# Kernel optimization log

Measured on AMD Instinct MI355X. Metric: run time of the kernel, lower is better.

The kernel has to match this reference:

```python
import math
import jax, jax.numpy as jnp
from jax import lax
import numpy as np

D_MODEL = 1024
BATCH = 4
SEQ = 8192
DEPTH = 2

N_MEM = 256
D_HYENA = 256
RW_HEADS = 6
RW_HEAD_DIM = 64
D_RWKV = RW_HEADS * RW_HEAD_DIM
GDN_HEADS = 6
GDN_HEAD_DIM = 64
D_GDN = GDN_HEADS * GDN_HEAD_DIM
D_MIX = D_HYENA + D_RWKV + D_GDN
HY_SHORT = 3
HY_BANDS = 16
HY_EMB = 1 + 2 * HY_BANDS
HY_FFN = 64
HY_FAST_DECAY = 0.3
HY_SLOW_DECAY = 1.5
HY_TARGET = 1e-2
RW_LORA_W = 64
RW_LORA_A = 64
RW_LORA_G = 128
RW_DECAY_SCALE = 0.606531
RW_GN_EPS = 64e-5
GDN_SHORT = 3
GDN_CHUNK = 64
XA_HEADS = 4
XA_HEAD_DIM = D_MODEL // XA_HEADS
D_FF = 2816
NORM_EPS = 1e-6
HY_COLS = 3 * D_HYENA
RW_COLS = 3 * D_RWKV + 2 * RW_LORA_W + 2 * RW_LORA_A + RW_LORA_G
GDN_COLS = 4 * D_GDN + 4 * GDN_HEADS
IN_COLS = HY_COLS + RW_COLS + GDN_COLS


def _split(t, sizes):
    return jnp.split(t, np.cumsum(sizes)[:-1].tolist(), axis=-1)


def rmsnorm(x, g, eps=NORM_EPS):
    xf = x.astype(jnp.float32)
    y = xf * lax.rsqrt(jnp.mean(xf * xf, axis=-1, keepdims=True) + eps)
    return (y * g.astype(jnp.float32)).astype(x.dtype)


def l2norm_heads(t, heads, eps=1e-6):
    B_, L, D = t.shape
    th = t.reshape(B_, L, heads, D // heads)
    th = th * lax.rsqrt(jnp.sum(th * th, axis=-1, keepdims=True) + eps)
    return th.reshape(B_, L, D)


def swiglu(x, w1, w3, w2):
    return (jax.nn.silu(x @ w1) * (x @ w3)) @ w2


def depthwise_conv(u, w):
    K = w.shape[0]
    return lax.conv_general_dilated(u, w[:, None, :].astype(u.dtype), window_strides=(1,),
                                    padding=[(K // 2, K // 2)],
                                    dimension_numbers=("NWC", "WIO", "NWC"),
                                    feature_group_count=u.shape[-1])


def token_shift(u, mu_prev, mu_next):
    prev = jnp.pad(u, ((0, 0), (1, 0), (0, 0)))[:, :-1]
    nxt = jnp.pad(u, ((0, 0), (0, 1), (0, 0)))[:, 1:]
    return u + mu_prev * (prev - u) + mu_next * (nxt - u)


def hyena_positional_features(L):
    t = jnp.linspace(0.0, 1.0, L, dtype=jnp.float32)[:, None]
    ang = 2.0 * math.pi * jnp.arange(L, dtype=jnp.float32)[:, None] / L
    bands = jnp.linspace(1e-4, HY_BANDS - 1, HY_BANDS, dtype=jnp.float32)[None, :]
    z = jnp.concatenate([t, jnp.cos(bands * ang), -jnp.sin(bands * ang)], axis=-1)
    return z, t


def hyena_filter(z, t, freq, w1, b1, w2, b2, w3, decay):
    f32 = jnp.float32
    freq = freq.astype(f32)
    h = jnp.sin(freq * (z @ w1.astype(f32) + b1.astype(f32)))
    h = jnp.sin(freq * (h @ w2.astype(f32) + b2.astype(f32)))
    h = (h @ w3.astype(f32)) * jnp.exp(-t * decay.astype(f32))
    h_fwd, h_bwd = h[:, :D_HYENA], h[:, D_HYENA:]
    kern = jnp.concatenate([h_fwd, jnp.zeros_like(h_fwd[:1]), h_bwd[:0:-1]], axis=0)
    return kern / jnp.sum(jnp.abs(kern), axis=0, keepdims=True)


def two_sided_long_conv(u, kern):
    L = u.shape[1]
    uf = jnp.fft.rfft(u.astype(jnp.float32), n=2 * L, axis=1)
    kf = jnp.fft.rfft(kern, n=2 * L, axis=0)
    return jnp.fft.irfft(uf * kf[None], n=2 * L, axis=1)[:, :L]


def hyena_mixer(p, kern, conv_w, conv_b, bias):
    p = depthwise_conv(p, conv_w) + conv_b
    x0, x1, v = _split(p, (D_HYENA, D_HYENA, D_HYENA))
    u = x1 * v
    y = two_sided_long_conv(u, kern).astype(u.dtype) + bias * u
    return x0 * y


def rwkv7_scan(r, w, k, v, a, b, reverse):
    B_, L, D = r.shape

    def to_heads(t):
        return t.reshape(B_, L, RW_HEADS, RW_HEAD_DIM).transpose(1, 0, 2, 3)

    def step(S, inp):
        r_t, w_t, k_t, v_t, a_t, b_t = inp
        sa = jnp.einsum("bhij,bhj->bhi", S, a_t)
        S = S * w_t[:, :, None, :] + sa[..., None] * b_t[:, :, None, :] + v_t[..., None] * k_t[:, :, None, :]
        return S, jnp.einsum("bhij,bhj->bhi", S, r_t)

    S0 = jnp.zeros((B_, RW_HEADS, RW_HEAD_DIM, RW_HEAD_DIM), jnp.float32)
    _, ys = lax.scan(step, S0, tuple(to_heads(t) for t in (r, w, k, v, a, b)), reverse=reverse)
    return ys.transpose(1, 0, 2, 3).reshape(B_, L, D)


def head_groupnorm(y, w, b, heads, eps):
    B_, L, D = y.shape
    yh = y.reshape(B_, L, heads, D // heads)
    mu = jnp.mean(yh, axis=-1, keepdims=True)
    var = jnp.mean(jnp.square(yh - mu), axis=-1, keepdims=True)
    return ((yh - mu) * lax.rsqrt(var + eps)).reshape(B_, L, D) * w + b


def rwkv7_mixer(p, mu_prev, mu_next, w_lora, w0, a_lora, a0, g_lora, k_k, k_a, r_k, gn_w, gn_b):
    f32 = jnp.float32
    p = token_shift(p, mu_prev, mu_next).astype(f32)
    r, k, v, lw_f, lw_b, la_f, la_b, lg = _split(
        p, (D_RWKV, D_RWKV, D_RWKV, RW_LORA_W, RW_LORA_W, RW_LORA_A, RW_LORA_A, RW_LORA_G))
    gate = jax.nn.sigmoid(lg) @ g_lora.astype(f32)
    kk = l2norm_heads(k * k_k, RW_HEADS)
    y = 0.0
    for d, (lw, la, rev) in enumerate(((lw_f, la_f, False), (lw_b, la_b, True))):
        log_w = -RW_DECAY_SCALE * jax.nn.sigmoid(w0[d] + jnp.tanh(lw) @ w_lora[d].astype(f32))
        a = jax.nn.sigmoid(a0[d] + la @ a_lora[d].astype(f32))
        k_d = k * (1.0 + (a - 1.0) * k_a)
        y = y + rwkv7_scan(r, jnp.exp(log_w), k_d, v, -kk, kk * a, rev)
    y = head_groupnorm(y, gn_w, gn_b, RW_HEADS, RW_GN_EPS)
    B_, L, _ = r.shape
    bonus = jnp.sum((r * k * r_k).reshape(B_, L, RW_HEADS, RW_HEAD_DIM), axis=-1, keepdims=True)
    y = y + (bonus * v.reshape(B_, L, RW_HEADS, RW_HEAD_DIM)).reshape(B_, L, D_RWKV)
    return y * gate


def chunk_gated_delta(q, k, v, g, beta):
    B_, L, H, N = q.shape
    C = GDN_CHUNK
    n = L // C

    def chunks(t):
        return t.reshape(B_, n, C, H, -1).transpose(0, 3, 1, 2, 4)

    def chunks_s(t):
        return t.reshape(B_, n, C, H).transpose(0, 3, 1, 2)

    qc, kc, vc = chunks(q), chunks(k), chunks(v)
    gc = jnp.cumsum(chunks_s(g), axis=-1)
    bc = chunks_s(beta)
    idx = jnp.arange(C)
    causal = idx[:, None] >= idx[None, :]
    decay = jnp.exp(jnp.where(causal, gc[..., :, None] - gc[..., None, :], -jnp.inf))
    kb = kc * bc[..., None]
    lower = jnp.einsum("bhncd,bhnsd->bhncs", kb, kc) * decay
    rhs = jnp.concatenate([vc * bc[..., None], kb * jnp.exp(gc)[..., None]], axis=-1)
    sol = lax.linalg.triangular_solve(lower, rhs, left_side=True, lower=True, unit_diagonal=True)
    u_c, w_c = sol[..., :N], sol[..., N:]
    attn = jnp.einsum("bhncd,bhnsd->bhncs", qc, kc) * decay
    q_dec = qc * jnp.exp(gc)[..., None]
    g_last = gc[..., -1]
    k_end = kc * jnp.exp(g_last[..., None] - gc)[..., None]

    def step(S, inp):
        u_i, w_i, attn_i, q_i, k_i, gl = inp
        v_new = u_i - jnp.einsum("bhcd,bhde->bhce", w_i, S)
        o_i = jnp.einsum("bhcd,bhde->bhce", q_i, S) + jnp.einsum("bhcs,bhse->bhce", attn_i, v_new)
        S = S * jnp.exp(gl)[..., None, None] + jnp.einsum("bhcd,bhce->bhde", k_i, v_new)
        return S, o_i

    xs = tuple(jnp.moveaxis(t, 2, 0) for t in (u_c, w_c, attn, q_dec, k_end, g_last))
    S0 = jnp.zeros((B_, H, N, N), jnp.float32)
    _, o = lax.scan(step, S0, xs)
    return o.transpose(1, 0, 3, 2, 4).reshape(B_, L, H, N)


def gdn_mixer(p, conv_w, a_log, dt_bias, norm_w):
    f32 = jnp.float32
    qkv, zg, a_f, a_b, b_f, b_b = _split(
        p, (3 * D_GDN, D_GDN, GDN_HEADS, GDN_HEADS, GDN_HEADS, GDN_HEADS))
    qkv = jax.nn.silu(depthwise_conv(qkv, conv_w)).astype(f32)
    q, k, v = _split(qkv, (D_GDN, D_GDN, D_GDN))
    B_, L, _ = q.shape
    q = l2norm_heads(q, GDN_HEADS) * (GDN_HEAD_DIM ** -0.5)
    k = l2norm_heads(k, GDN_HEADS)
    hd = lambda t: t.reshape(B_, L, GDN_HEADS, GDN_HEAD_DIM)
    q, k, v = hd(q), hd(k), hd(v)
    o = 0.0
    for d, (ag, bg, rev) in enumerate(((a_f, b_f, False), (a_b, b_b, True))):
        g = -jnp.exp(a_log[d].astype(f32)) * jax.nn.softplus(ag.astype(f32) + dt_bias[d])
        beta = jax.nn.sigmoid(bg.astype(f32))
        if rev:
            o_d = chunk_gated_delta(q[:, ::-1], k[:, ::-1], v[:, ::-1], g[:, ::-1], beta[:, ::-1])[:, ::-1]
        else:
            o_d = chunk_gated_delta(q, k, v, g, beta)
        o = o + o_d
    o = o * lax.rsqrt(jnp.mean(o * o, axis=-1, keepdims=True) + NORM_EPS) * norm_w
    o = o * jax.nn.silu(hd(zg.astype(f32)))
    return o.reshape(B_, L, D_GDN)


def memory_cross_attention(h, mem_n, wq, wk, wv, wo):
    B_, L, _ = h.shape
    M = mem_n.shape[1]
    q = (h @ wq).reshape(B_, L, XA_HEADS, XA_HEAD_DIM)
    k = (mem_n @ wk).reshape(B_, M, XA_HEADS, XA_HEAD_DIM)
    v = (mem_n @ wv).reshape(B_, M, XA_HEADS, XA_HEAD_DIM)
    s = jnp.einsum("blhd,bmhd->bhlm", q, k).astype(jnp.float32) * (XA_HEAD_DIM ** -0.5)
    pr = jax.nn.softmax(s, axis=-1).astype(v.dtype)
    o = jnp.einsum("bhlm,bmhd->blhd", pr, v).reshape(B_, L, D_MODEL)
    return o @ wo


def setup_inputs(seed: int = 0) -> dict:
    key = jax.random.key(seed)
    ks = iter(jax.random.split(key, 96))
    f32 = jnp.float32

    def nrm(shape, scale):
        return scale * jax.random.normal(next(ks), shape, f32)

    def gain(shape):
        return 1.0 + 0.05 * jax.random.normal(next(ks), shape, f32)

    def unif(shape, lo, hi):
# ... rest of the reference not shown
```

## Files before the change

kernel.hip:

```cpp
#include <hip/hip_runtime.h>
#include <hip/hip_bf16.h>
#include <hip/hip_cooperative_groups.h>
#include <cstdio>
namespace cg = cooperative_groups;

typedef unsigned short u16;
using bf16x8 = __attribute__((ext_vector_type(8))) short;
using f32x4 = __attribute__((ext_vector_type(4))) float;

#define DEVI __device__ __forceinline__

constexpr int T_ = 32768, L_ = 8192, NB_ = 4, DM = 1024, DFF = 2816, INC = 3864, INCP = 4096;
constexpr int NTHR = 512, NWV = NTHR / 64;

constexpr size_t OFF_WA = 0;
constexpr size_t OFF_WB = OFF_WA + 11534336;
constexpr size_t OFF_WKV = OFF_WB + 5767168;
constexpr size_t OFF_MEMN = OFF_WKV + 8388608;
constexpr size_t OFF_KM = OFF_MEMN + 2097152;
constexpr size_t OFF_VT = OFF_KM + 4194304;
constexpr size_t OFF_RK = OFF_VT + 4194304;
constexpr size_t OFF_UB = OFF_RK + 16777216;
constexpr size_t OFF_YC = OFF_UB + 20971520;
constexpr size_t OFF_HN = OFF_YC + 16777216;
// ... 30 lines not shown
DEVI float bflo(unsigned v) { return __uint_as_float(v << 16); }
DEVI float bfhi(unsigned v) { return __uint_as_float(v & 0xffff0000u); }
DEVI unsigned pack2(float a, float b) { return cvtpk(a, b); }
DEVI float sigm(float x) { return frcp(1.f + __expf(-x)); }
DEVI float siluf(float x) { return x * frcp(1.f + __expf(-x)); }

DEVI void unpack8(uint4 v, float* f) {
  f[0] = bflo(v.x); f[1] = bfhi(v.x); f[2] = bflo(v.y); f[3] = bfhi(v.y);
  f[4] = bflo(v.z); f[5] = bfhi(v.z); f[6] = bflo(v.w); f[7] = bfhi(v.w);
}
DEVI uint4 pack8(const float* f) {
  uint4 v; v.x = pack2(f[0], f[1]); v.y = pack2(f[2], f[3]); v.z = pack2(f[4], f[5]); v.w = pack2(f[6], f[7]);
  return v;
}

template <int CTRL> DEVI float dppf(float x) {
  return __int_as_float(__builtin_amdgcn_update_dpp(0, __float_as_int(x), CTRL, 0xf, 0xf, true));
}
DEVI float allsum16(float x) {
  x += dppf<0xB1>(x);
  x += dppf<0x4E>(x);
  x += dppf<0x141>(x);
  x += dppf<0x140>(x);
  return x;
}
DEVI float allsum8(float x) {
  x += dppf<0xB1>(x);
  x += dppf<0x4E>(x);
  x += dppf<0x141>(x);
  return x;
}
DEVI int otid() { int t = threadIdx.x; asm volatile("" : "+v"(t)); return t; }
template <class Tp> DEVI const Tp* opq(const Tp* p) { asm volatile("" : "+v"(p)); return p; }
typedef float f32x2 __attribute__((ext_vector_type(2)));
DEVI float dot4(float s0, float s1, float s2, float s3, const float4& k) {
  f32x2 t = f32x2{s0, s1} * f32x2{k.x, k.y};
  t = __builtin_elementwise_fma(f32x2{s2, s3}, f32x2{k.z, k.w}, t);
  return t.x + t.y;
}
DEVI float wavesum(float x) {
  for (int o = 32; o > 0; o >>= 1) x += __shfl_xor(x, o, 64);
  return x;
}

DEVI void convert_phase(const float* __restrict__ W0, const float* __restrict__ W1, int K, int N, int Npad,
                              u16* __restrict__ Wt, char* smem, int bid, int nb) {
  float* tile = (float*)smem;
  const int tid = otid();
  const int kt = K / 64;
  const int ntiles = (Npad / 64) * kt;
  const int NW = W1 ? N / 2 : N;
  for (int t = bid; t < ntiles; t += nb) {
    const int n0 = (t / kt) * 64, k0 = (t % kt) * 64;
#pragma unroll 4
    for (int i = 0; i < 64 / NWV; ++i) {
      int kk = i * NWV + (tid >> 6), nn = tid & 63, R = n0 + nn;
      float v = 0.f;
      if (R < N) {
        if (W1) {
          int g = R >> 5, wi = R & 31;
          const float* src = (wi < 16) ? W0 : W1;
          v = src[(size_t)(k0 + kk) * NW + g * 16 + (wi & 15)];
        } else {
          v = W0[(size_t)(k0 + kk) * NW + R];
        }
      }
      tile[kk * 65 + nn] = v;
    }
    __syncthreads();
#pragma unroll 4
    for (int i = 0; i < 64 / NWV; ++i) {
      int nn = i * NWV + (tid >> 6), kk = tid & 63;
      Wt[(size_t)(n0 + nn) * K + k0 + kk] = f2bf(tile[kk * 65 + nn]);
    }
    __syncthreads();
  }
}

template <bool OUT_F32>
DEVI void rmsnorm_phase(const float* __restrict__ x, const float* __restrict__ g, void* outp, int rows, int bid,
                              int nb) {
  const int tid_ = otid();
  const int lane = tid_ & 63, wv = tid_ >> 6;
  const bool sliced = (rows == T_ && nb == 256);
  const int r0_ = sliced ? ((bid & 7) * 4096 + (bid >> 3) * 128 + wv) : (bid * NWV + wv);
  const int rend_ = sliced ? ((bid & 7) * 4096 + (bid >> 3) * 128 + 128) : rows;
  const int rstep_ = sliced ? NWV : nb * NWV;
  for (int r = r0_; r < rend_; r += rstep_) {
    const float* xr = x + (size_t)r * DM;
    float4 v[4];
    float ss = 0.f;
#pragma unroll
    for (int i = 0; i < 4; ++i) {
      v[i] = *(const float4*)(xr + i * 256 + lane * 4);
      ss += v[i].x * v[i].x + v[i].y * v[i].y + v[i].z * v[i].z + v[i].w * v[i].w;
    }
    ss = wavesum(ss);
    const float sc = rsqrtf(ss * (1.f / DM) + 1e-6f);
#pragma unroll
    for (int i = 0; i < 4; ++i) {
      float4 gg = *(const float4*)(g + i * 256 + lane * 4);
      float a = v[i].x * sc * gg.x, b = v[i].y * sc * gg.y, c = v[i].z * sc * gg.z, d = v[i].w * sc * gg.w;
      if (OUT_F32) {
        *(float4*)((float*)outp + (size_t)r * DM + i * 256 + lane * 4) = make_float4(a, b, c, d);
      } else {
        uint2 o; o.x = pack2(a, b); o.y = pack2(c, d);
        *(uint2*)((u16*)outp + (size_t)r * DM + i * 256 + lane * 4) = o;
      }
    }
  }
}

namespace pg8 {
#define PG8_LAS __attribute__((address_space(3)))
typedef unsigned u32x4 __attribute__((ext_vector_type(4)));
constexpr int BM = 256, BK = 64, HALF = 128, HTB = HALF * BK * 2, NXCD = 8, WGM = 8;
DEVI int lds_byte(int r, int c) { const int st = (r >> 4) * 2 + (c >> 5), rr = r & 15, cc = c & 31, ob = rr * 64 + cc * 2; return st * 1024 + (ob ^ (((ob >> 9) & 1) << 5)); }
DEVI void stage_rc(int b, int& R, int& C) { const int st = b / 1024, sb = b % 1024, swz = sb ^ (((sb >> 9) & 1) << 5); R = (st >> 1) * 16 + swz / 64; C = (st & 1) * 32 + (swz % 64) / 2; }
DEVI int perm32(int rho) { const int n = rho >> 4, i = rho & 15; return 8 * (i >> 2) + 4 * n + (i & 3); }
struct Unit { int pm, pn; };
struct Gemm { const u16* A; const u16* Bt; int M, N, K; };
struct StaticOrder {
  int nM, nN, nwg, G, c;
  DEVI void init(int M, int N, int G_, int c_) { nM = M / BM; nN = N / BM; nwg = nM * nN; G = G_; c = c_; }
  DEVI bool next(int i, Unit& u) const {
    const long L = (long)i * G + c; if (L >= nwg) return false;
    int wgid = (int)L; { const int q = nwg / NXCD, r = nwg % NXCD, xcd = wgid % NXCD, off = wgid / NXCD; wgid = (xcd < r ? xcd * (q + 1) : r * (q + 1) + (xcd - r) * q) + off; }
    const int nig = WGM * nN, gid = wgid / nig, fm = gid * WGM, gsz = (nM - fm) < WGM ? (nM - fm) : WGM;
    u.pm = fm + ((wgid % nig) % gsz); u.pn = (wgid % nig) / gsz; return true;
  }
};
DEVI unsigned cvt_pk_bf16(float lo, float hi) { return cvtpk(lo, hi); }

struct EpiBf16 {
  static constexpr bool PERM = true;
  u16* O; int ldc; int N;
  DEVI void operator()(const f32x4 (&acc)[2][2][4][2], const Unit& u, int wr, int wc, int fr, int fq) const {
    const int row0 = u.pm * BM + wr * 64 + fr, col0 = u.pn * BM + wc * 32 + 8 * fq;
#pragma unroll
    for (int ai = 0; ai < 2; ++ai)
#pragma unroll
      for (int m = 0; m < 4; ++m) {
        u16* rowp = O + (size_t)(row0 + ai * HALF + m * 16) * ldc + col0;
#pragma unroll
        for (int bj = 0; bj < 2; ++bj) {
          const f32x4 v0 = acc[ai][bj][m][0], v1 = acc[ai][bj][m][1];
          u32x4 w; w.x = cvt_pk_bf16(v0[0], v0[1]); w.y = cvt_pk_bf16(v0[2], v0[3]); w.z = cvt_pk_bf16(v1[0], v1[1]); w.w = cvt_pk_bf16(v1[2], v1[3]);
          if (col0 + bj * HALF < N) *(u32x4*)(rowp + bj * HALF) = w;
        }
      }
  }
};
struct EpiSwiglu {
  static constexpr bool PERM = false;
  u16* U; int ldu;
  DEVI void operator()(const f32x4 (&acc)[2][2][4][2], const Unit& u, int wr, int wc, int fr, int fq) const {
    const int row0 = u.pm * BM + wr * 64 + fr;
#pragma unroll
    for (int ai = 0; ai < 2; ++ai)
#pragma unroll
      for (int m = 0; m < 4; ++m) {
        u16* rowp = U + (size_t)(row0 + ai * HALF + m * 16) * ldu;
#pragma unroll
        for (int bj = 0; bj < 2; ++bj) {
          const int g32 = (u.pn * BM + bj * HALF + wc * 32) >> 5;
          const f32x4 a = acc[ai][bj][m][0], b = acc[ai][bj][m][1];
          uint2 w;
          w.x = cvt_pk_bf16(siluf(a[0]) * b[0], siluf(a[1]) * b[1]);
          w.y = cvt_pk_bf16(siluf(a[2]) * b[2], siluf(a[3]) * b[3]);
          *(uint2*)(rowp + g32 * 16 + 4 * fq) = w;
        }
// ... 469 lines not shown
  float kv[8], kkn[8];
#pragma unroll
  for (int e = 0; e < 8; ++e) { kv[e] = 0.f; kkn[e] = 0.f; }
  float yacc = 0.f;

  struct RwOps { float4 ka, kb, ra, rb; float vi; float2 sc; };
  struct RwUpd { float4 da, db, ba, bb, wa, wb; };
  auto scan_seg = [&](const float* cb, int seg) {
    auto ldops = [&](int s) {
      RwOps r;
      const float* o = cb + 2048 + s * 64 + j8;
      r.ka = *(const float4*)(o); r.kb = *(const float4*)(o + 4);
      r.ra = *(const float4*)(o - 2048); r.rb = *(const float4*)(o - 2048 + 4);
      r.vi = cb[10240 + s * 64 + rowi];
      r.sc = *(const float2*)(cb + 12288 + s * 2);
      return r;
    };
    auto ldupd = [&](int s) {
      RwUpd r;
      const float* o = cb + 2048 + s * 64 + j8;
      r.da = *(const float4*)(o + 2048); r.db = *(const float4*)(o + 2048 + 4);
      r.ba = *(const float4*)(o + 4096); r.bb = *(const float4*)(o + 4096 + 4);
      r.wa = *(const float4*)(o + 6144); r.wb = *(const float4*)(o + 6144 + 4);
      return r;
    };
    RwOps cur = ldops(seg * 8);
#pragma unroll
    for (int i_ = 0; i_ < 8; ++i_) {
      const int s = seg * 8 + i_;
      const RwUpd up = ldupd(s);
      const RwOps nxt = ldops(seg * 8 + ((i_ + 1) & 7));
      float dA = dot8(S, cur.ka, cur.kb);
      float dB = dot8(S, cur.ra, cur.rb);
      const f32x2 vi2 = f32x2{cur.vi, cur.vi};
      const f32x2 A0 = __builtin_elementwise_fma(S[0], f32x2{up.wa.x, up.wa.y}, vi2 * f32x2{up.da.x, up.da.y});
      const f32x2 A1 = __builtin_elementwise_fma(S[1], f32x2{up.wa.z, up.wa.w}, vi2 * f32x2{up.da.z, up.da.w});
      const f32x2 A2 = __builtin_elementwise_fma(S[2], f32x2{up.wb.x, up.wb.y}, vi2 * f32x2{up.db.x, up.db.y});
      const f32x2 A3 = __builtin_elementwise_fma(S[3], f32x2{up.wb.z, up.wb.w}, vi2 * f32x2{up.db.z, up.db.w});
      const float sa = allsum8(dA);
      dB = allsum8(dB);
      const float y = dB + sa * cur.sc.x + cur.vi * cur.sc.y;
      const f32x2 sa2 = f32x2{sa, sa};
      S[0] = __builtin_elementwise_fma(sa2, f32x2{up.ba.x, up.ba.y}, A0);
      S[1] = __builtin_elementwise_fma(sa2, f32x2{up.ba.z, up.ba.w}, A1);
      S[2] = __builtin_elementwise_fma(sa2, f32x2{up.bb.x, up.bb.y}, A2);
      S[3] = __builtin_elementwise_fma(sa2, f32x2{up.bb.z, up.bb.w}, A3);
      yacc = (e8 == i_) ? y : yacc;
      cur = nxt;
    }
    s_y[(seg * 8 + e8) * 32 + pw * 8 + row8] = yacc;
  };

  constexpr int NC = L_ / 32;
  if (cons) {
    for (int c = 0; c <= NC; ++c) {
      const float* cb = s_buf + ((c + 1) & 1) * BUFF;
      const bool cact = c >= 1;
      if (cact) scan_seg(cb, 0);
      __syncthreads();
      if (cact) scan_seg(cb, 1);
      __syncthreads();
      if (cact) scan_seg(cb, 2);
      __syncthreads();
    if (cact) {
        scan_seg(cb, 3);
        const int t2 = lane >> 1, hf = lane & 1;
        const float4 o4 = *(const float4*)(s_y + t2 * 32 + pw * 8 + hf * 4);
        const int ts = (c - 1) * 32 + t2;
        const int t = d ? (L_ - 1 - ts) : ts;
        uint2 o; o.x = pack2(o4.x, o4.y); o.y = pack2(o4.z, o4.w);
        *(uint2*)(Yd + ((size_t)(b * L_ + t)) * 384 + h * 64 + rg2 * 32 + pw * 8 + hf * 4) = o;
      }
    __syncthreads();
    }
  } else {
    const float* mp_ = s_mu + jg * 8;
    const float* mn_ = s_mu + 320 + jg * 8;
    for (int c = 0; c <= NC; ++c) {
      float* pb = s_buf + (c & 1) * BUFF;
      const bool pact = c < NC;
      const bool pnext = c + 1 < NC;
      const int tn_ = (c + 1) * 32 + tl;
      const int tnx = d ? (L_ - 1 - tn_) : tn_;
      if (pact) {
        float rr[8], lw[8], la[8];
        shift8(q[9], q[10], q[11], mp_ + 192, mn_ + 192, lw);
        shift8(q[12], q[13], q[14], mp_ + 256, mn_ + 256, la);
        shift8(q[0], q[1], q[2], mp_, mn_, rr);
#pragma unroll
        for (int e = 0; e < 8; ++e) lw[e] = 1.f - 2.f * frcp(1.f + __expf(2.f * lw[e]));
        *(uint4*)(s_lw + tl * 72 + jg * 8) = pack8(lw);
        *(uint4*)(s_la + tl * 72 + jg * 8) = pack8(la);
        st8f(pb + tl * 64 + jg * 8, rr);
      }
      if (pnext) {
#pragma unroll
        for (int dt = 0; dt < 3; ++dt) {
          q[9 + dt] = ldrow8(P, b, tnx + dt - 1, clw);
          q[12 + dt] = ldrow8(P, b, tnx + dt - 1, cla);
          q[0 + dt] = ldrow8(P, b, tnx + dt - 1, cr);
        }
      }
      __syncthreads();
      if (pact) {
#pragma unroll
        for (int mt = 0; mt < 2; ++mt) {
          f32x4 aw = {0.f, 0.f, 0.f, 0.f}, aa = {0.f, 0.f, 0.f, 0.f};
#pragma unroll
          for (int ks = 0; ks < 2; ++ks) {
            bf16x8 xw = *(const bf16x8*)(s_lw + (mt * 16 + fr) * 72 + ks * 32 + fq * 8);
            bf16x8 xa = *(const bf16x8*)(s_la + (mt * 16 + fr) * 72 + ks * 32 + fq * 8);
            aw = __builtin_amdgcn_mfma_f32_16x16x32_bf16(xw, fW[ks], aw, 0, 0, 0);
            aa = __builtin_amdgcn_mfma_f32_16x16x32_bf16(xa, fA[ks], aa, 0, 0, 0);
          }
#pragma unroll
          for (int j = 0; j < 4; ++j) {
            int t2 = mt * 16 + fq * 4 + j, jj = pw * 16 + fr;
            pb[8192 + t2 * 64 + jj] = __expf(-0.606531f * sigm(aw[j] + w0v));
            s_a[t2 * 64 + jj] = sigm(aa[j] + a0v);
          }
        }
        float vv[8];
        shift8(q[6], q[7], q[8], mp_ + 128, mn_ + 128, vv);
        st8f(pb + 10240 + tl * 64 + jg * 8, vv);
      }
      if (pnext) {
#pragma unroll
        for (int dt = 0; dt < 3; ++dt) q[6 + dt] = ldrow8(P, b, tnx + dt - 1, cvv);
      }
      __syncthreads();
      if (pact) {
        shift8(q[3], q[4], q[5], mp_ + 64, mn_ + 64, kv);
        float kkc[8];
        ld8f(s_mu + 640 + jg * 8, kkc);
        float ss = 0.f;
#pragma unroll
        for (int e = 0; e < 8; ++e) { kkn[e] = kv[e] * kkc[e]; ss += kkn[e] * kkn[e]; }
        ss = allsum8(ss);
        const float inv = rsqrtf(ss + 1e-6f);
        float nk[8];
#pragma unroll
        for (int e = 0; e < 8; ++e) { kkn[e] *= inv; nk[e] = -kkn[e]; }
        st8f(pb + 2048 + tl * 64 + jg * 8, nk);
      }
      if (pnext) {
#pragma unroll
        for (int dt = 0; dt < 3; ++dt) q[3 + dt] = ldrow8(P, b, tnx + dt - 1, ck);
      }
      __syncthreads();
      if (pact) {
        float av[8], kac[8], kd[8], bb[8], rr[8], wv8[8];
        ld8f(s_a + tl * 64 + jg * 8, av);
        ld8f(pb + tl * 64 + jg * 8, rr);
        ld8f(pb + 8192 + tl * 64 + jg * 8, wv8);
        ld8f(s_mu + 704 + jg * 8, kac);
        float br = 0.f, kr = 0.f;
#pragma unroll
        for (int e = 0; e < 8; ++e) {
          kd[e] = kv[e] * (1.f + (av[e] - 1.f) * kac[e]);
          bb[e] = kkn[e] * av[e];
          br += bb[e] * rr[e];
          kr += kd[e] * rr[e];
          rr[e] *= wv8[e];
        }
        br = allsum8(br);
        kr = allsum8(kr);
        st8f(pb + 4096 + tl * 64 + jg * 8, kd);
        st8f(pb + 6144 + tl * 64 + jg * 8, bb);
        st8f(pb + tl * 64 + jg * 8, rr);
        if (jg == 0) *(float2*)(pb + 12288 + tl * 2) = make_float2(br, kr);
      }
      __syncthreads();
    }
  }
}

DEVI void gdscan_pc_item(KP p, int l, int item, char* smem) {
  const int tid = otid();
  const int lane = tid & 63, wv = tid >> 6;
  const bool cons = wv < 4;
  const int rg2 = item & 1, d = (item >> 1) & 1, bh = item >> 2, h = bh % 6, b = bh / 6;
  constexpr int BUFF = 6272;
  float* s_buf = (float*)smem;
  float* s_y = s_buf + 2 * BUFF;
  const u16* P = (const u16*)(p->ws + OFF_BIG);
  u16* Yd = (u16*)(p->ws + OFF_YGD) + (size_t)d * T_ * 384;
  const float* cw = p->in[I_GCW] + l * 3 * 1152;
  const int pt = tid & 255, tl = pt >> 3, jg = pt & 7, pw = wv & 3;
  const int lq = h * 64 + jg * 8, lk = 384 + lq, lv = 768 + lq;
  const float negA = -__expf(p->in[I_GALOG][(l * 2 + d) * 6 + h]);
  const float dtb = p->in[I_GDT][(l * 2 + d) * 6 + h];
  const int cag = 3840 + d * 6 + h, cbg = 3852 + d * 6 + h;
  const int row8 = lane >> 3, e8 = lane & 7;
  const int col_e = rg2 * 32 + pw * 8 + row8;
  const int j8 = e8 * 8;
  f32x2 S[4];
#pragma unroll
  for (int i = 0; i < 4; ++i) S[i] = f32x2{0.f, 0.f};
  float yacc = 0.f;

  uint4 q[9];
#pragma unroll
  for (int i = 0; i < 9; ++i) q[i] = make_uint4(0, 0, 0, 0);
  u16 rag = 0, rbg = 0;
  if (!cons) {
    int t = d ? (L_ - 1 - tl) : tl;
#pragma unroll
    for (int dt = 0; dt < 3; ++dt) {
      q[0 + dt] = ldrow8(P, b, t + dt - 1, 2304 + lq);
      q[3 + dt] = ldrow8(P, b, t + dt - 1, 2304 + lk);
      q[6 + dt] = ldrow8(P, b, t + dt - 1, 2304 + lv);
    }
    { const u16* pr_ = P + ((size_t)(b * L_ + t)) * INC; rag = pr_[cag]; rbg = pr_[cbg]; }
  }
  struct GdOps { float4 ka, kb, qa, qb, sc; float ve; };
  auto scan_seg = [&](const float* cb, int seg) {
    auto ldops = [&](int s) {
      GdOps r;
      const float* o = cb + 2048 + s * 64 + j8;
      r.ka = *(const float4*)(o); r.kb = *(const float4*)(o + 4);
      r.qa = *(const float4*)(o - 2048); r.qb = *(const float4*)(o - 2048 + 4);
      r.ve = cb[4096 + s * 64 + col_e];
      r.sc = *(const float4*)(cb + 6144 + s * 4);
      return r;
    };
    GdOps cur = ldops(seg * 16);
#pragma unroll
    for (int i_ = 0; i_ < 16; ++i_) {
      const int s = seg * 16 + i_;
      const GdOps nxt = ldops(seg * 16 + ((i_ + 1) & 15));
// ... 116 lines not shown
    for (int ks = 0; ks < 4; ++ks) {
      bf16x8 af[4], bfr[3];
#pragma unroll
      for (int m = 0; m < 4; ++m) af[m] = *(const bf16x8*)(s_sg + (m * 16 + fr) * 136 + ks * 32 + fq * 8);
#pragma unroll
      for (int n = 0; n < 3; ++n) bfr[n] = *(const bf16x8*)(GT + ((wv * 3 + n) * 16 + fr) * 128 + ks * 32 + fq * 8);
#pragma unroll
      for (int m = 0; m < 4; ++m)
#pragma unroll
        for (int n = 0; n < 3; ++n) acc[m][n] = __builtin_amdgcn_mfma_f32_16x16x32_bf16(af[m], bfr[n], acc[m][n], 0, 0, 0);
    }
#pragma unroll
    for (int m = 0; m < 4; ++m)
#pragma unroll
      for (int n = 0; n < 3; ++n)
#pragma unroll
        for (int j = 0; j < 4; ++j) s_gate[(m * 16 + fq * 4 + j) * 388 + (wv * 3 + n) * 16 + fr] = acc[m][n][j];
  }
  __syncthreads();
  for (int h = 0; h < 6; ++h) {
    const int hc = h * 64 + jg * 8;
    {
      float y[8], yb8[8];
      unpack8(*(const uint4*)(YR + (size_t)tok * 384 + hc), y);
      unpack8(*(const uint4*)(YR + (size_t)(T_ + tok) * 384 + hc), yb8);
#pragma unroll
      for (int e = 0; e < 8; ++e) y[e] += yb8[e];
      float s = 0.f;
#pragma unroll
      for (int e = 0; e < 8; ++e) s += y[e];
      const float mu = allsum8(s) * (1.f / 64.f);
      float vs = 0.f;
#pragma unroll
      for (int e = 0; e < 8; ++e) { y[e] -= mu; vs += y[e] * y[e]; }
      const float rstd = rsqrtf(allsum8(vs) * (1.f / 64.f) + 64e-5f);
      float gw[8], gb[8], rk[8], rr[8], kv[8], vv[8];
      ld8f(p->in[I_GNW] + l * 384 + hc, gw);
      ld8f(p->in[I_GNB] + l * 384 + hc, gb);
      ld8f(p->in[I_RK] + l * 384 + hc, rk);
      const int cr = 768 + hc, ck = 1152 + hc, cv = 1536 + hc;
      shift8(ldrow8(P, b, t - 1, cr), ldrow8(P, b, t, cr), ldrow8(P, b, t + 1, cr), mup + hc, mun + hc, rr);
      shift8(ldrow8(P, b, t - 1, ck), ldrow8(P, b, t, ck), ldrow8(P, b, t + 1, ck), mup + 384 + hc, mun + 384 + hc, kv);
      shift8(ldrow8(P, b, t - 1, cv), ldrow8(P, b, t, cv), ldrow8(P, b, t + 1, cv), mup + 768 + hc, mun + 768 + hc, vv);
      float bs = 0.f;
#pragma unroll
      for (int e = 0; e < 8; ++e) bs += rr[e] * kv[e] * rk[e];
      bs = allsum8(bs);
      float gate[8];
      ld8f(s_gate + tl * 388 + hc, gate);
      float o[8];
#pragma unroll
      for (int e = 0; e < 8; ++e) o[e] = (y[e] * rstd * gw[e] + gb[e] + bs * vv[e]) * gate[e];
      *(uint4*)(Yo + (size_t)tok * DM + 256 + hc) = pack8(o);
    }
    {
      float o[8], nw[8], zg[8], ob8[8];
      unpack8(*(const uint4*)(YG + (size_t)tok * 384 + hc), o);
      unpack8(*(const uint4*)(YG + (size_t)(T_ + tok) * 384 + hc), ob8);
#pragma unroll
      for (int e = 0; e < 8; ++e) o[e] += ob8[e];
      float ms = 0.f;
#pragma unroll
      for (int e = 0; e < 8; ++e) ms += o[e] * o[e];
      const float rs = rsqrtf(allsum8(ms) * (1.f / 64.f) + 1e-6f);
      ld8f(p->in[I_GNORM] + l * 64 + jg * 8, nw);
      unpack8(ldrow8(P, b, t, 3456 + hc), zg);
#pragma unroll
      for (int e = 0; e < 8; ++e) o[e] = o[e] * rs * nw[e] * siluf(zg[e]);
      *(uint4*)(Yo + (size_t)tok * DM + 640 + hc) = pack8(o);
    }
  }
  __syncthreads();
}

DEVI void attn_phase(KP p, int l, char* smem, int bid, int nb) {
  u16* sKV = (u16*)smem;
  u16* sP = sKV + 64 * 264;
  const int tid = otid(), lane = tid & 63, wv = tid >> 6, fr = lane & 15, fq = lane >> 4;
  const u16* Q = (const u16*)(p->ws + OFF_BIG);
  const u16* KM = (const u16*)(p->ws + OFF_KM) + (size_t)l * 1024 * 1024;
  const u16* VT = (const u16*)(p->ws + OFF_VT) + (size_t)l * 1024 * 1024;
  u16* O = (u16*)(p->ws + OFF_HN);
  u16* myP = sP + wv * 16 * 264;
  const bool sliced = (nb == 256);
  for (int ii = bid; ii < 1024; ii += nb) {
    int it = ii;
    if (sliced) {
      const int rr = ii >> 8, x = bid & 7, j = (bid >> 3) + 32 * rr;
      it = (j & 3) | ((((x & 1) * 32) + (j >> 2)) << 2) | ((x >> 1) << 8);
    }
    const int h = it & 3, qt = (it >> 2) & 63, b = it >> 8;
    const int tok0 = b * L_ + qt * 128 + wv * 16;
    uint4 R0, R1, R2, R3;
    const int lrow = tid >> 5, lc = (tid & 31) * 8;
    const u16* kbase = KM + (size_t)(b * 256 + lrow) * DM + h * 256 + lc;
    const u16* vbase = VT + (size_t)(h * 256 + lrow) * 1024 + b * 256 + lc;
#define ATT_LDK(ch_) do { const u16* g_ = kbase + (size_t)(ch_) * 64 * DM; R0 = *(const uint4*)(g_); R1 = *(const uint4*)(g_ + 16 * DM); \
      R2 = *(const uint4*)(g_ + 32 * DM); R3 = *(const uint4*)(g_ + 48 * DM); } while (0)
#define ATT_LDV(dc_) do { const u16* g_ = vbase + (size_t)(dc_) * 64 * 1024; R0 = *(const uint4*)(g_); R1 = *(const uint4*)(g_ + 16 * 1024); \
      R2 = *(const uint4*)(g_ + 32 * 1024); R3 = *(const uint4*)(g_ + 48 * 1024); } while (0)
#define ATT_ST() do { u16* d_ = sKV + lrow * 264 + lc; *(uint4*)(d_) = R0; *(uint4*)(d_ + 16 * 264) = R1; \
      *(uint4*)(d_ + 32 * 264) = R2; *(uint4*)(d_ + 48 * 264) = R3; } while (0)
    ATT_LDK(0);
    bf16x8 qf[8];
#pragma unroll
    for (int ks = 0; ks < 8; ++ks)
      qf[ks] = *(const bf16x8*)(Q + (size_t)(tok0 + fr) * DM + h * 256 + ks * 32 + fq * 8);
    f32x4 sc[16];
#pragma unroll
    for (int i = 0; i < 16; ++i) sc[i] = f32x4{0.f, 0.f, 0.f, 0.f};
#pragma unroll
    for (int ch = 0; ch < 4; ++ch) {
      __syncthreads();
      ATT_ST();
      __syncthreads();
      if (ch < 3) ATT_LDK(ch + 1); else ATT_LDV(0);
#pragma unroll
      for (int nt = 0; nt < 4; ++nt) {
#pragma unroll
        for (int ks = 0; ks < 8; ++ks) {
          bf16x8 kf = *(const bf16x8*)(sKV + (nt * 16 + fr) * 264 + ks * 32 + fq * 8);
          sc[ch * 4 + nt] = __builtin_amdgcn_mfma_f32_16x16x32_bf16(qf[ks], kf, sc[ch * 4 + nt], 0, 0, 0);
        }
      }
    }
#pragma unroll
    for (int j = 0; j < 4; ++j) {
      float mx = -1e30f;
#pragma unroll
      for (int i = 0; i < 16; ++i) mx = fmaxf(mx, sc[i][j]);
#pragma unroll
      for (int o = 1; o < 16; o <<= 1) mx = fmaxf(mx, __shfl_xor(mx, o, 64));
      float sum = 0.f;
#pragma unroll
      for (int i = 0; i < 16; ++i) {
        float e = __expf((sc[i][j] - mx) * 0.0625f);
        sc[i][j] = e;
        sum += e;
      }
      sum = allsum16(sum);
      const float inv = frcp(sum);
#pragma unroll
      for (int i = 0; i < 16; ++i) myP[(fq * 4 + j) * 264 + i * 16 + fr] = f2bf(sc[i][j] * inv);
    }
#pragma unroll
    for (int dc = 0; dc < 4; ++dc) {
      __syncthreads();
      ATT_ST();
      __syncthreads();
      if (dc < 3) ATT_LDV(dc + 1);
      f32x4 oa[4];
#pragma unroll
      for (int nt = 0; nt < 4; ++nt) oa[nt] = f32x4{0.f, 0.f, 0.f, 0.f};
#pragma unroll
      for (int ks = 0; ks < 8; ++ks) {
        bf16x8 pf = *(const bf16x8*)(myP + fr * 264 + ks * 32 + fq * 8);
#pragma unroll
        for (int nt = 0; nt < 4; ++nt) {
          bf16x8 vf = *(const bf16x8*)(sKV + (nt * 16 + fr) * 264 + ks * 32 + fq * 8);
          oa[nt] = __builtin_amdgcn_mfma_f32_16x16x32_bf16(pf, vf, oa[nt], 0, 0, 0);
        }
      }
#pragma unroll
      for (int nt = 0; nt < 4; ++nt)
#pragma unroll
        for (int j = 0; j < 4; ++j)
          O[(size_t)(tok0 + fq * 4 + j) * DM + h * 256 + dc * 64 + nt * 16 + fr] = f2bf(oa[nt][j]);
    }
    __syncthreads();
#undef ATT_LDK
#undef ATT_LDV
#undef ATT_ST
  }
// ... 129 lines not shown
#define p (opqk(kp0))
  cg::grid_group grid = cg::this_grid();
  __shared__ uint4 xb_words;
  if (threadIdx.x == 0) xb_words = make_uint4(0u, 0u, 0u, 0u);
  __syncthreads();
  const XcdBarrier xb = xcd_barrier_post((unsigned*)(kp0->ws + OFF_BAR), (volatile LAS unsigned*)&xb_words);
  const int bid = blockIdx.x, nb = gridDim.x;
#define ws (p->ws)
#define WA ((u16*)(ws + OFF_WA))
#define WB ((u16*)(ws + OFF_WB))
#define WKV ((u16*)(ws + OFF_WKV))
#define MEMN ((u16*)(ws + OFF_MEMN))
#define HN ((u16*)(ws + OFF_HN))
#define BIG ((u16*)(ws + OFF_BIG))
#define X (p->out)

  {
  for (int l = 0; l < 2; ++l) {
    convert_phase(p->in[I_WK] + (size_t)l * DM * DM, nullptr, DM, DM, DM, WKV + (size_t)(l * 2 + 0) * DM * DM, smem, bid, nb);
    convert_phase(p->in[I_WV] + (size_t)l * DM * DM, nullptr, DM, DM, DM, WKV + (size_t)(l * 2 + 1) * DM * DM, smem, bid, nb);
  }
  rmsnorm_phase<false>(p->in[I_MEM], p->in[I_MEMNORM], MEMN, 1024, bid, nb);
  hyfilter_phase(p, smem, bid, nb);
  if (gridDim.x == 0x7fffffffu) grid.sync();
  xcd_barrier(xb);
  for (int l = 0; l < 2; ++l) {
    run_gemm(smem, MEMN, WKV + (size_t)(l * 2 + 0) * DM * DM, 1024, 1024, DM,
             pg8::EpiBf16{(u16*)(ws + OFF_KM) + (size_t)l * DM * DM, DM, DM}, bid, (l * 32) % nb, 16);
    run_gemm(smem, WKV + (size_t)(l * 2 + 1) * DM * DM, MEMN, 1024, 1024, DM,
             pg8::EpiBf16{(u16*)(ws + OFF_VT) + (size_t)l * DM * DM, DM, DM}, bid, (l * 32 + 16) % nb, 16);
  }
  hynorm_phase(p, smem, (bid + nb - 64 % nb) % nb, nb);
  xcd_barrier(xb);
  }
  for (int rs_ = 0; rs_ < REP_SYNC; ++rs_) xcd_barrier(xb);

  for (int l = 0; l < 2; ++l) {
    const float* xin = (l == 0) ? p->in[I_X] : X;
    rmsnorm_phase<false>(xin, p->in[I_NFFN1] + l * DM, HN, T_, bid, nb);
    convert_phase(p->in[I_F1W1] + (size_t)l * DM * DFF, p->in[I_F1W3] + (size_t)l * DM * DFF, DM, 2 * DFF, 2 * DFF, WA, smem, bid, nb);
    convert_phase(p->in[I_F1W2] + (size_t)l * DFF * DM, nullptr, DFF, DM, DM, WB, smem, bid, nb);
    xcd_barrier(xb);
    for (int rep_ = 0; rep_ < REP_G1; ++rep_) {
      run_gemm(smem, HN, WA, T_, 2 * DFF, DM, pg8::EpiSwiglu{BIG, DFF}, bid, 0, nb);
      xcd_barrier(xb);
    }
    run_gemm(smem, BIG, WB, T_, DM, DFF, pg8::EpiResid{X, xin, 0.5f}, bid, 0, nb);
    xcd_barrier(xb);
    rmsnorm_phase<false>(X, p->in[I_NMIX] + l * DM, HN, T_, bid, nb);
    convert_phase(p->in[I_WIN] + (size_t)l * DM * INC, nullptr, DM, INC, INCP, WA, smem, bid, nb);
    convert_phase(p->in[I_WOUT] + (size_t)l * DM * DM, nullptr, DM, DM, DM, WB, smem, bid, nb);
    convert_phase(p->in[I_GLORA] + (size_t)l * 128 * 384, nullptr, 128, 384, 384, WKV, smem, (bid + 128) % nb, nb);
    xcd_barrier(xb);
    run_gemm(smem, HN, WA, T_, INCP, DM, pg8::EpiBf16{BIG, INC, INC}, bid, 0, nb);
    xcd_barrier(xb);
    const bool hy_own_prep = (nb == 256);
    if (!hy_own_prep) {
      hyprep_phase(p, l, smem, bid, nb);
      xcd_barrier(xb);
    }
    for (int rep_ = 0; rep_ < REP_MIX; ++rep_) {
      if (rep_ > 0) xcd_barrier(xb);
      const int t5 = otid();
      const int half = t5 >> 8, tl5 = t5 & 255;
      char* hsm = smem + half * SCAN_SMEM;
      for (int r = bid; r < 256; r += nb) {
        if (r < 192) {
          const int q_ = (r < 96) ? r : r - 96;
          const int it_ = (((q_ >> 4) * 8 + (q_ & 7)) << 1) | ((q_ >> 3) & 1);
          if (r < 96) rwscan_pc_item(p, l, it_, smem);
          else gdscan_pc_item(p, l, it_, smem);
        }
        else if (EN_HY) {
          if (hy_own_prep) {
            hyprep_phase(p, l, smem, r - 192, 64);
            sub_barrier((unsigned*)(ws + OFF_BAR) + 3520 + 64 * l, 64u);
          }
          for (int c = r - 192; c < 256; c += 64) hyconv_item(p, l, c, smem);
        }
      }
    }
    xcd_barrier(xb);
    for (int rep_ = 0; rep_ < REP_POST; ++rep_) {
      {
        const bool sl_ = (nb == 256);
        const int it0_ = sl_ ? (64 * (bid & 7) + 2 * (bid >> 3)) : bid;
        const int its_ = sl_ ? 1 : nb;
        const int itn_ = sl_ ? 2 : 512;
#pragma unroll 1
        for (int k_ = 0; k_ < itn_; ++k_) {
          const int it = it0_ + k_ * its_;
          if (it >= 512) break;
          post_tok_item(p, l, it, smem);
        }
      }
      xcd_barrier(xb);
    }
    run_gemm(smem, HN, WB, T_, DM, DM, pg8::EpiResid{X, X, 1.0f}, bid, 0, nb);
    xcd_barrier(xb);
    for (int rep_ = 0; rep_ < REP_NORM; ++rep_)
    rmsnorm_phase<false>(X, p->in[I_NXA] + l * DM, HN, T_, bid, nb);
    convert_phase(p->in[I_WQ] + (size_t)l * DM * DM, nullptr, DM, DM, DM, WA, smem, bid, nb);
    convert_phase(p->in[I_WO] + (size_t)l * DM * DM, nullptr, DM, DM, DM, WB, smem, bid, nb);
    xcd_barrier(xb);
#if EN_XA
    run_gemm(smem, HN, WA, T_, DM, DM, pg8::EpiBf16{BIG, DM, DM}, bid, 0, nb);
    xcd_barrier(xb);
    for (int rep_ = 0; rep_ < REP_ATT; ++rep_) {
      attn_phase(p, l, smem, bid, nb);
      xcd_barrier(xb);
    }
    run_gemm(smem, HN, WB, T_, DM, DM, pg8::EpiResid{X, X, 1.0f}, bid, 0, nb);
    xcd_barrier(xb);
#endif
    rmsnorm_phase<false>(X, p->in[I_NFFN2] + l * DM, HN, T_, bid, nb);
    convert_phase(p->in[I_F2W1] + (size_t)l * DM * DFF, p->in[I_F2W3] + (size_t)l * DM * DFF, DM, 2 * DFF, 2 * DFF, WA, smem, bid, nb);
    convert_phase(p->in[I_F2W2] + (size_t)l * DFF * DM, nullptr, DFF, DM, DM, WB, smem, bid, nb);
    xcd_barrier(xb);
    for (int rep_ = 0; rep_ < REP_G1; ++rep_) {
      run_gemm(smem, HN, WA, T_, 2 * DFF, DM, pg8::EpiSwiglu{BIG, DFF}, bid, 0, nb);
      xcd_barrier(xb);
    }
    run_gemm(smem, BIG, WB, T_, DM, DFF, pg8::EpiResid{X, X, 0.5f}, bid, 0, nb);
    xcd_barrier(xb);
  }
  rmsnorm_phase<true>(X, p->in[I_NFINAL], X, T_, bid, nb);
#undef p
#undef ws
#undef WA
#undef WB
#undef WKV
#undef MEMN
#undef HN
#undef BIG
#undef X
}

extern "C" void kernel_launch(void* const* d_in, const int* in_sizes, int n_in, void* d_out, int out_size, void* d_ws,
                              size_t ws_size, hipStream_t stream) {
  static int grid_blocks = 0;
  if (!grid_blocks) {
    int dev = 0, cus = 0, per_cu = 0;
    (void)hipGetDevice(&dev);
    (void)hipDeviceGetAttribute(&cus, hipDeviceAttributeMultiprocessorCount, dev);
    (void)hipOccupancyMaxActiveBlocksPerMultiprocessor(&per_cu, fwd_megakernel, NTHR, 0);
    if (per_cu != 1) per_cu = 1;
    grid_blocks = cus * per_cu;
  }
  Params p{};
  for (int i = 0; i < 46; ++i) p.in[i] = (const float*)d_in[i];
  p.out = (float*)d_out;
  p.ws = (char*)d_ws;
  (void)hipMemsetAsync((char*)d_ws + OFF_BAR, 0, 16384, stream);
  void* args[] = {&p};
  hipError_t e = hipLaunchCooperativeKernel((void*)fwd_megakernel, dim3(grid_blocks), dim3(NTHR), args, 0, stream);
  if (e != hipSuccess) fprintf(stderr, "cooperative launch failed: %s (grid %d)\n", hipGetErrorString(e), grid_blocks);
}
```

Before: 7.519 ms.

## Drop XCD-sliced work mapping and inline RWKV row loads with edge-only zeroing

Removes the XCD-aware remapping of rows and items in the rmsnorm, attention and post-token phases, returning them to a plain bid-strided distribution. In the RWKV scan, the per-element ldrow8 calls with bounds checks are replaced by direct pointer loads from a precomputed row base. Out-of-range neighbour rows are zeroed only on the last chunk. The remapping removal gives up L2 locality per XCD. The inline loads aim to cut address arithmetic and branching in the scan's prefetch path.

```diff
diff --git a/kernel.hip b/kernel.hip
--- a/kernel.hip
+++ b/kernel.hip
@@ -136,11 +136,7 @@
                               int nb) {
   const int tid_ = otid();
   const int lane = tid_ & 63, wv = tid_ >> 6;
-  const bool sliced = (rows == T_ && nb == 256);
-  const int r0_ = sliced ? ((bid & 7) * 4096 + (bid >> 3) * 128 + wv) : (bid * NWV + wv);
-  const int rend_ = sliced ? ((bid & 7) * 4096 + (bid >> 3) * 128 + 128) : rows;
-  const int rstep_ = sliced ? NWV : nb * NWV;
-  for (int r = r0_; r < rend_; r += rstep_) {
+  for (int r = bid * NWV + wv; r < rows; r += nb * NWV) {
     const float* xr = x + (size_t)r * DM;
     float4 v[4];
     float ss = 0.f;
@@ -776,6 +772,12 @@
       const bool pnext = c + 1 < NC;
       const int tn_ = (c + 1) * 32 + tl;
       const int tnx = d ? (L_ - 1 - tn_) : tn_;
+      const u16* rw0_ = P + ((size_t)(b * L_ + tnx)) * INC;
+      const u16* rk0 = rw0_ + (h * 64 + jg * 8);
+      const u16* rl0 = rw0_ + (d * 64 + jg * 8);
+      const bool edge = pnext && (c + 1 == NC - 1);
+      const bool zm = edge && (tnx - 1 < 0), zp = edge && (tnx + 1 >= L_);
+      const uint4 zero4 = make_uint4(0, 0, 0, 0);
       if (pact) {
         float rr[8], lw[8], la[8];
         shift8(q[9], q[10], q[11], mp_ + 192, mn_ + 192, lw);
@@ -788,11 +790,12 @@
         st8f(pb + tl * 64 + jg * 8, rr);
       }
       if (pnext) {
-#pragma unroll
-        for (int dt = 0; dt < 3; ++dt) {
-          q[9 + dt] = ldrow8(P, b, tnx + dt - 1, clw);
-          q[12 + dt] = ldrow8(P, b, tnx + dt - 1, cla);
-          q[0 + dt] = ldrow8(P, b, tnx + dt - 1, cr);
+        q[9] = *(const uint4*)(rl0 + 1920 - INC); q[10] = *(const uint4*)(rl0 + 1920); q[11] = *(const uint4*)(rl0 + 1920 + INC);
+        q[12] = *(const uint4*)(rl0 + 2048 - INC); q[13] = *(const uint4*)(rl0 + 2048); q[14] = *(const uint4*)(rl0 + 2048 + INC);
+        q[0] = *(const uint4*)(rk0 + 768 - INC); q[1] = *(const uint4*)(rk0 + 768); q[2] = *(const uint4*)(rk0 + 768 + INC);
+        if (edge) {
+          if (zm) { q[9] = zero4; q[12] = zero4; q[0] = zero4; }
+          if (zp) { q[11] = zero4; q[14] = zero4; q[2] = zero4; }
         }
       }
       __syncthreads();
@@ -819,8 +822,8 @@
         st8f(pb + 10240 + tl * 64 + jg * 8, vv);
       }
       if (pnext) {
-#pragma unroll
-        for (int dt = 0; dt < 3; ++dt) q[6 + dt] = ldrow8(P, b, tnx + dt - 1, cvv);
+        q[6] = *(const uint4*)(rk0 + 1536 - INC); q[7] = *(const uint4*)(rk0 + 1536); q[8] = *(const uint4*)(rk0 + 1536 + INC);
+        if (edge) { if (zm) q[6] = zero4; if (zp) q[8] = zero4; }
       }
       __syncthreads();
       if (pact) {
@@ -838,8 +841,8 @@
         st8f(pb + 2048 + tl * 64 + jg * 8, nk);
       }
       if (pnext) {
-#pragma unroll
-        for (int dt = 0; dt < 3; ++dt) q[3 + dt] = ldrow8(P, b, tnx + dt - 1, ck);
+        q[3] = *(const uint4*)(rk0 + 1152 - INC); q[4] = *(const uint4*)(rk0 + 1152); q[5] = *(const uint4*)(rk0 + 1152 + INC);
+        if (edge) { if (zm) q[3] = zero4; if (zp) q[5] = zero4; }
       }
       __syncthreads();
       if (pact) {
@@ -1122,13 +1125,7 @@
   const u16* VT = (const u16*)(p->ws + OFF_VT) + (size_t)l * 1024 * 1024;
   u16* O = (u16*)(p->ws + OFF_HN);
   u16* myP = sP + wv * 16 * 264;
-  const bool sliced = (nb == 256);
-  for (int ii = bid; ii < 1024; ii += nb) {
-    int it = ii;
-    if (sliced) {
-      const int rr = ii >> 8, x = bid & 7, j = (bid >> 3) + 32 * rr;
-      it = (j & 3) | ((((x & 1) * 32) + (j >> 2)) << 2) | ((x >> 1) << 8);
-    }
+  for (int it = bid; it < 1024; it += nb) {
     const int h = it & 3, qt = (it >> 2) & 63, b = it >> 8;
     const int tok0 = b * L_ + qt * 128 + wv * 16;
     uint4 R0, R1, R2, R3;
@@ -1424,18 +1421,7 @@
     }
     xcd_barrier(xb);
     for (int rep_ = 0; rep_ < REP_POST; ++rep_) {
-      {
-        const bool sl_ = (nb == 256);
-        const int it0_ = sl_ ? (64 * (bid & 7) + 2 * (bid >> 3)) : bid;
-        const int its_ = sl_ ? 1 : nb;
-        const int itn_ = sl_ ? 2 : 512;
-#pragma unroll 1
-        for (int k_ = 0; k_ < itn_; ++k_) {
-          const int it = it0_ + k_ * its_;
-          if (it >= 512) break;
-          post_tok_item(p, l, it, smem);
-        }
-      }
+      for (int it = bid; it < 512; it += nb) post_tok_item(p, l, it, smem);
       xcd_barrier(xb);
     }
     run_gemm(smem, HN, WB, T_, DM, DM, pg8::EpiResid{X, X, 1.0f}, bid, 0, nb);
```

Result: no change. 7.456 ms (-0.8%).
